# Kernel optimization log

Measured on AMD Instinct MI355X. Metric: run time of the kernel, lower is better.

The kernel has to match this reference:

```python
import math
import jax, jax.numpy as jnp
from jax import lax
import numpy as np

D_MODEL = 1024
BATCH = 4
SEQ = 8192
DEPTH = 2
DEC_BATCH = 32
DEC_SEQ = 1
PAST_LEN = 16384

D_MIX = D_MODEL
POOL_WINDOWS = (2, 4, 8, 16)
N_POOL_GROUPS = len(POOL_WINDOWS)
D_POOL = D_MIX // 4
POOL_GROUP = D_POOL // N_POOL_GROUPS
POOL_BUF = max(POOL_WINDOWS) - 1

HEAD_DIM = 64
N_ATT_HEADS = (D_MIX // 4) // HEAD_DIM
D_ATT = N_ATT_HEADS * HEAD_DIM
DILATED = ((128, 1), (512, 4), (2048, 16))
ATT_WIN = max(w for w, _ in DILATED)
ATT_BLOCK = 128
ROPE_THETA = 10000.0

D_SSM = D_MIX - D_POOL - D_ATT
SSM_HEAD_DIM = 64
N_SSM_HEADS = D_SSM // SSM_HEAD_DIM
SSM_STATE = 128
SSM_GROUPS = 2
CONV_WIDTH = 4
SSM_CHUNK = 128
D_CONV = D_SSM + 2 * SSM_GROUPS * SSM_STATE
D_IN_PROJ = D_POOL + 3 * D_ATT + D_SSM + D_CONV + N_SSM_HEADS

D_FF = ((8 * D_MODEL // 3 + 127) // 128) * 128
RMS_EPS = 1e-6


def rms_norm(x, g):
    xf = x.astype(jnp.float32)
    y = xf * lax.rsqrt(jnp.mean(xf * xf, -1, keepdims=True) + RMS_EPS)
    return (y * g.astype(jnp.float32)).astype(x.dtype)


def swiglu(x, w_gate, w_up, w_down):
    return jnp.matmul(jax.nn.silu(jnp.matmul(x, w_gate)) * jnp.matmul(x, w_up), w_down)


def rope(x, pos):
    half = x.shape[-1] // 2
    inv = ROPE_THETA ** (-jnp.arange(half, dtype=jnp.float32) / half)
    ang = pos.astype(jnp.float32)[:, None] * inv[None]
    cos = jnp.cos(ang)[None, :, None, :]
    sin = jnp.sin(ang)[None, :, None, :]
    x1, x2 = x[..., :half], x[..., half:]
    return jnp.concatenate([x1 * cos - x2 * sin, x2 * cos + x1 * sin], -1)


def split_proj(proj):
    cuts = np.cumsum([D_POOL, D_ATT, D_ATT, D_ATT, D_SSM, D_CONV]).tolist()
    return jnp.split(proj, cuts, axis=-1)


def pool_mix(u, pos, pool_w, pool_scale):
    n, L, _ = u.shape
    pad = max(POOL_WINDOWS)
    cs = jnp.pad(jnp.cumsum(u, axis=1), ((0, 0), (pad, 0), (0, 0)))
    means = []
    for g, w in enumerate(POOL_WINDOWS):
        c = cs[:, :, g * POOL_GROUP:(g + 1) * POOL_GROUP]
        s = c[:, pad:pad + L] - c[:, pad - w:pad - w + L]
        cnt = jnp.minimum(w, pos + 1).astype(jnp.float32)
        means.append(s / cnt[None, :, None])
    d = jnp.stack(means, 2) - u.reshape(n, L, N_POOL_GROUPS, POOL_GROUP)
    y = jnp.einsum('nlgc,gcd->nlgd', d, pool_w).reshape(n, L, D_POOL)
    return y * pool_scale


def dilated_branch_prompt(q, k, v, dil, n_back):
    b, S, h, e = q.shape
    L = S // dil
    nb = -(-L // ATT_BLOCK)
    Lp = nb * ATT_BLOCK

    def to_res(t):
        return jnp.pad(t.reshape(b, L, dil, h, e), ((0, 0), (0, Lp - L), (0, 0), (0, 0), (0, 0)))

    def band(t):
        tp = jnp.pad(t, ((0, 0), (ATT_BLOCK, 0), (0, 0), (0, 0), (0, 0)))
        prev = tp[:, :Lp].reshape(b, nb, ATT_BLOCK, dil, h, e)
        cur = t.reshape(b, nb, ATT_BLOCK, dil, h, e)
        return jnp.concatenate([prev, cur], 2)

    qb = to_res(q).reshape(b, nb, ATT_BLOCK, dil, h, e)
    kb, vb = band(to_res(k)), band(to_res(v))
    s = jnp.einsum('bnqrhe,bnkrhe->bnrhqk', qb, kb) / math.sqrt(e)
    i = jnp.arange(ATT_BLOCK)[:, None]
    j = jnp.arange(2 * ATT_BLOCK)[None]
    dist = ATT_BLOCK + i - j
    blk = jnp.arange(nb)[:, None, None]
    valid = (dist >= 0) & (dist <= n_back) & ((blk > 0) | (j >= ATT_BLOCK))
    s = jnp.where(valid[None, :, None, None], s, -jnp.inf)
    m = jnp.max(s, -1, keepdims=True)
    p = jnp.exp(s - m)
    l = jnp.sum(p, -1, keepdims=True)
    o = jnp.einsum('bnrhqk,bnkrhe->bnqrhe', p / l, vb)
    lse = jnp.transpose((m + jnp.log(l))[..., 0], (0, 1, 4, 2, 3))
    o = o.reshape(b, Lp, dil, h, e)[:, :L].reshape(b, S, h, e)
    lse = lse.reshape(b, Lp, dil, h)[:, :L].reshape(b, S, h)
    return o, lse


def dilated_branch_sample(q, kc, vc, dil, n_back, lb):
    T, e = q.shape[1], q.shape[-1]
    idx = lb + jnp.arange(T)[:, None] - dil * jnp.arange(n_back + 1)[None]
    valid = idx >= 0
    idx = jnp.maximum(idx, 0)
    kg, vg = kc[:, idx], vc[:, idx]
    s = jnp.einsum('nthe,ntjhe->nthj', q, kg) / math.sqrt(e)
    s = jnp.where(valid[None, :, None, :], s, -jnp.inf)
    m = jnp.max(s, -1, keepdims=True)
    p = jnp.exp(s - m)
    l = jnp.sum(p, -1, keepdims=True)
    o = jnp.einsum('nthj,ntjhe->nthe', p / l, vg)
    return o, (m + jnp.log(l))[..., 0]


def combine_by_denominator(outs, lses):
    wts = jax.nn.softmax(jnp.stack(lses, 0), axis=0)
    return jnp.einsum('gnth,gnthe->nthe', wts, jnp.stack(outs, 0))


def causal_conv(u, w, bias):
    L = u.shape[1] - (CONV_WIDTH - 1)
    return sum(u[:, t:t + L] * w[t] for t in range(CONV_WIDTH)) + bias


def split_ssm(u):
    n, L, _ = u.shape
    gn = SSM_GROUPS * SSM_STATE
    xs = u[..., :D_SSM].reshape(n, L, N_SSM_HEADS, SSM_HEAD_DIM)
    bm = u[..., D_SSM:D_SSM + gn].reshape(n, L, SSM_GROUPS, SSM_STATE)
    cm = u[..., D_SSM + gn:].reshape(n, L, SSM_GROUPS, SSM_STATE)
    return xs, bm, cm


def ssd_chunked(x, dt, a, bm, cm):
    b, S, H, P = x.shape
    G, N = bm.shape[2], bm.shape[3]
    J = H // G
    Q = SSM_CHUNK
    nc = S // Q
    xc = x.reshape(b, nc, Q, G, J, P)
    dtc = dt.reshape(b, nc, Q, G, J)
    bc = bm.reshape(b, nc, Q, G, N)
    cc = cm.reshape(b, nc, Q, G, N)
    acs = jnp.cumsum(dtc * a.reshape(G, J), axis=2)
    diff = acs[:, :, :, None] - acs[:, :, None]
    causal = jnp.tril(jnp.ones((Q, Q), bool))
    decay = jnp.exp(jnp.where(causal[:, :, None, None], diff, -jnp.inf))
    cb = jnp.einsum('bclgn,bcsgn->bclsg', cc, bc)
    mat = cb[..., None] * decay * dtc[:, :, None]
    y_diag = jnp.einsum('bclsgj,bcsgjp->bclgjp', mat, xc)
    decay_end = jnp.exp(acs[:, :, -1:] - acs)
    states = jnp.einsum('bclgn,bclgj,bclgjp->bcgjpn', bc, decay_end * dtc, xc)
    chunk_decay = jnp.exp(acs[:, :, -1])

    def step(h, inp):
        st, dec = inp
        return dec[..., None, None] * h + st, h

    h0 = jnp.zeros((b, G, J, P, N), x.dtype)
    h_last, h_prev = lax.scan(step, h0, (jnp.moveaxis(states, 1, 0), jnp.moveaxis(chunk_decay, 1, 0)))
    h_prev = jnp.moveaxis(h_prev, 0, 1)
    y_off = jnp.einsum('bclgn,bcgjpn,bclgj->bclgjp', cc, h_prev, jnp.exp(acs))
    return (y_diag + y_off).reshape(b, S, H, P), h_last.reshape(b, H, P, N)


def ssd_recurrent(x, dt, a, bm, cm, h0):
    J = x.shape[2] // bm.shape[2]
    bh = jnp.repeat(bm, J, axis=2)
    ch = jnp.repeat(cm, J, axis=2)

    def step(h, inp):
        xt, dtt, bt, ct = inp
        h = jnp.exp(dtt * a)[..., None, None] * h + (dtt[..., None] * xt)[..., None] * bt[:, :, None, :]
        return h, jnp.einsum('nhpk,nhk->nhp', h, ct)

    h_last, ys = lax.scan(step, h0, tuple(jnp.moveaxis(t, 1, 0) for t in (x, dt, bh, ch)))
    return jnp.moveaxis(ys, 0, 1), h_last


def ssm_gate_norm(y, xs, z, d_skip, ssm_norm):
    n, L = xs.shape[:2]
    y = (y + d_skip[:, None] * xs).reshape(n, L, D_SSM) * jax.nn.silu(z)
    yg = y.reshape(n, L, SSM_GROUPS, D_SSM // SSM_GROUPS)
    yg = yg * lax.rsqrt(jnp.mean(yg * yg, -1, keepdims=True) + RMS_EPS)
    return yg.reshape(n, L, D_SSM) * ssm_norm


def mixer_prompt(hn, w_in, pool_w, pool_scale, conv_w, conv_b, dt_bias, a_log, d_skip, ssm_norm, w_out):
    n, L, _ = hn.shape
    xa, q, k, v, z, xbc, dtr = split_proj(jnp.matmul(hn, w_in).astype(jnp.float32))
    pos = jnp.arange(L)
    ya = pool_mix(xa, pos, pool_w, pool_scale)
    q = rope(q.reshape(n, L, N_ATT_HEADS, HEAD_DIM), pos)
    k = rope(k.reshape(n, L, N_ATT_HEADS, HEAD_DIM), pos)
    v = v.reshape(n, L, N_ATT_HEADS, HEAD_DIM)
    outs, lses = [], []
    for win, dil in DILATED:
        o, lse = dilated_branch_prompt(q, k, v, dil, win // dil)
        outs.append(o)
        lses.append(lse)
    yb = combine_by_denominator(outs, lses).reshape(n, L, D_ATT)
    u = jax.nn.silu(causal_conv(jnp.pad(xbc, ((0, 0), (CONV_WIDTH - 1, 0), (0, 0))), conv_w, conv_b))
    xs, bm, cm = split_ssm(u)
    dt = jax.nn.softplus(dtr + dt_bias)
    y, h_last = ssd_chunked(xs, dt, -jnp.exp(a_log.astype(jnp.float32)), bm, cm)
    yc = ssm_gate_norm(y, xs, z, d_skip, ssm_norm)
    out = jnp.matmul(jnp.concatenate([ya, yb, yc], -1).astype(hn.dtype), w_out)
    wb = min(ATT_WIN, L)
    return out, (xa[:, -POOL_BUF:], k[:, -wb:], v[:, -wb:], xbc[:, -(CONV_WIDTH - 1):], h_last)


def mixer_sample(hn, c_pool, c_k, c_v, s_conv, s_ssm, w_in, pool_w, pool_scale, conv_w, conv_b,
                 dt_bias, a_log, d_skip, ssm_norm, w_out):
    n, T, _ = hn.shape
    f32 = jnp.float32
    xa, q, k, v, z, xbc, dtr = split_proj(jnp.matmul(hn, w_in).astype(f32))
    pos = PAST_LEN + jnp.arange(T)
    xa_cat = jnp.concatenate([c_pool.astype(f32), xa], 1)
    pos_cat = PAST_LEN - POOL_BUF + jnp.arange(POOL_BUF + T)
    ya = pool_mix(xa_cat, pos_cat, pool_w, pool_scale)[:, POOL_BUF:]
    q = rope(q.reshape(n, T, N_ATT_HEADS, HEAD_DIM), pos)
    k = rope(k.reshape(n, T, N_ATT_HEADS, HEAD_DIM), pos)
    v = v.reshape(n, T, N_ATT_HEADS, HEAD_DIM)
    lb = c_k.shape[1]
    kc = jnp.concatenate([c_k.astype(f32), k], 1)
    vc = jnp.concatenate([c_v.astype(f32), v], 1)
    outs, lses = [], []
    for win, dil in DILATED:
        o, lse = dilated_branch_sample(q, kc, vc, dil, win // dil, lb)
        outs.append(o)
        lses.append(lse)
    yb = combine_by_denominator(outs, lses).reshape(n, T, D_ATT)
# ... rest of the reference not shown
```

## Files before the change

kernel.hip:

```cpp
#include <hip/hip_runtime.h>
#include <hip/hip_cooperative_groups.h>
#include <cstdio>
#include <cstdint>
namespace cg = cooperative_groups;

typedef unsigned short bf16_t;
typedef short bf16x8 __attribute__((ext_vector_type(8)));
typedef float f32x4 __attribute__((ext_vector_type(4)));

#define NT 512
constexpr int MP = 32768;
constexpr int MS = 32;
constexpr int MTOK = MP + MS;
constexpr int MPAD = 33024;
constexpr int DM = 1024, DFF = 2816, NPROJ = 2560, WINLD = 2568;
constexpr float EPS = 1e-6f;

constexpr size_t SZ_WGU = 5632ull * 1024 * 2, SZ_WD = 1024ull * 2816 * 2, SZ_WIN = 2560ull * 1024 * 2, SZ_WOUT = 1024ull * 1024 * 2;
constexpr size_t OFF_WGU1 = 0, OFF_WD1 = OFF_WGU1 + SZ_WGU, OFF_WIN = OFF_WD1 + SZ_WD, OFF_WOUT = OFF_WIN + SZ_WIN,
                 OFF_WGU2 = OFF_WOUT + SZ_WOUT, OFF_WD2 = OFF_WGU2 + SZ_WGU, LAYER_W = OFF_WD2 + SZ_WD;
constexpr size_t WS_XB = 2 * LAYER_W;
constexpr size_t WS_HB = WS_XB + (size_t)MPAD * 1024 * 2;
constexpr size_t WS_CAT = WS_HB + (size_t)MPAD * 2816 * 2;
constexpr size_t WS_OG = WS_CAT + (size_t)MPAD * 1024 * 2;
// ... 353 lines not shown
#pragma unroll
        for (int ks = 0; ks < NKS; ++ks) {
            const int k0 = w * kw + ks * 32 + fq * 8;
            a0[ks] = *(const bf16x8*)(A + (size_t)fr * lda + k0); a1[ks] = *(const bf16x8*)(A + (size_t)(16 + fr) * lda + k0);
            b0[ks] = *(const bf16x8*)(Bt + (size_t)(brow0 + fr) * K + k0);
            if (NB == 2) b1[ks] = *(const bf16x8*)(Bt + (size_t)(brow1 + fr) * K + k0);
        }
#pragma unroll
        for (int ks = 0; ks < NKS; ++ks) {
            acc[0][0] = MFMA16(b0[ks], a0[ks], acc[0][0]); acc[0][1] = MFMA16(b0[ks], a1[ks], acc[0][1]);
            if (NB == 2) { acc[NB - 1][0] = MFMA16(b1[ks], a0[ks], acc[NB - 1][0]); acc[NB - 1][1] = MFMA16(b1[ks], a1[ks], acc[NB - 1][1]); }
        }
    }
    if (RS) {
#pragma unroll
        for (int rr = 0; rr < 4; ++rr) { const float ss = wave_sum(rsv[rr]); if (lane == 0) rsd[w * 4 + rr] = rsqrtf(ss * (1.f / 1024.f) + EPS); }
    }
#pragma unroll
    for (int nb = 0; nb < NB; ++nb)
#pragma unroll
        for (int mt = 0; mt < 2; ++mt) { float4 v; v.x = acc[nb][mt][0]; v.y = acc[nb][mt][1]; v.z = acc[nb][mt][2]; v.w = acc[nb][mt][3];
            *(float4*)(red + (((w * NB + nb) * 2 + mt) * 64 + lane) * 4) = v; }
    __syncthreads();
    {
        const int mt = tid >> 8, ln = (tid >> 2) & 63, jj = tid & 3;
        float v0 = 0.f, v1 = 0.f;
#pragma unroll
        for (int ww = 0; ww < 8; ++ww) {
            v0 += red[(((ww * NB + 0) * 2 + mt) * 64 + ln) * 4 + jj];
            if (NB == 2) v1 += red[(((ww * NB + NB - 1) * 2 + mt) * 64 + ln) * 4 + jj];
        }
        const float rs = RS ? rsd[mt * 16 + (ln & 15)] : 1.f;
        fin(mt * 16 + (ln & 15), (ln >> 4) * 4 + jj, v0 * rs, v1 * rs);
    }
}

struct FinGU { bf16_t* H; int c0; __device__ __forceinline__ void operator()(int m, int j, float g, float u) const { const int col = (c0 & ~31) + 8 * (j >> 2) + 4 * ((c0 >> 4) & 1) + (j & 3); H[(size_t)(MP + m) * DFF + col] = f2bf(silu(g) * u); } };
struct FinRes { bf16_t* XB; float scale; int c0; __device__ __forceinline__ void operator()(int m, int j, float v, float) const { const size_t o = (size_t)(MP + m) * DM + (c0 & ~31) + 8 * (j >> 2) + 4 * ((c0 >> 4) & 1) + (j & 3); XB[o] = f2bf(bf2f(XB[o]) + scale * v); } };
struct FinProj { bf16_t* P; int c0; __device__ __forceinline__ void operator()(int m, int j, float v, float) const { const int col = (c0 & ~31) + 8 * (j >> 2) + 4 * ((c0 >> 4) & 1) + (j & 3); P[(size_t)(MP + m) * NPROJ + col] = f2bf(v); } };

__device__ __forceinline__ void transpose_tile(const float* __restrict__ src, int ldn, int K, int k0, int c0, bf16_t* __restrict__ dst, int drow0, const float* __restrict__ gk, bool perm) {
    SMEM_DECL;
    float* tile = (float*)smem;
    const int tid = otid();
    __syncthreads();
    {
        float4 v[8];
#pragma unroll
        for (int r = 0; r < 8; ++r) { const int id = tid + r * NT, k = id >> 4, n4 = (id & 15) * 4; v[r] = *(const float4*)(src + (size_t)(k0 + k) * ldn + c0 + n4); }
#pragma unroll
        for (int r = 0; r < 8; ++r) { const int id = tid + r * NT, k = id >> 4, n4 = (id & 15) * 4; const float gs = gk ? gk[k0 + k] : 1.f;
            float* t = tile + k * 65 + n4; t[0] = v[r].x * gs; t[1] = v[r].y * gs; t[2] = v[r].z * gs; t[3] = v[r].w * gs; }
    }
    __syncthreads();
#pragma unroll
    for (int r = 0; r < 4; ++r) {
        const int id = tid + r * NT, a = id & 3, n16 = (id >> 2) & 15, rest = id >> 6, n = (rest & 3) * 16 + n16, kc = (rest >> 2) * 4 + a;
        const int c32 = n & 31, nd = perm ? (n & ~31) + 16 * ((c32 >> 2) & 1) + 4 * (c32 >> 3) + (c32 & 3) : n;
        const float* t = tile + (8 * kc) * 65 + n;
        uint4 o; o.x = pk2(t[0], t[65]); o.y = pk2(t[130], t[195]); o.z = pk2(t[260], t[325]); o.w = pk2(t[390], t[455]);
        *(uint4*)(dst + (size_t)(drow0 + nd) * K + k0 + 8 * kc) = o;
    }
}

__device__ void weights_phase(KP p) {
    for (int it = blockIdx.x; it < 2 * 1280; it += gridDim.x) {
        const int L = it / 1280; int r = it % 1280;
        unsigned char* wb = p->ws + (size_t)L * LAYER_W;
        if (r < 528 || r >= 752) {
            const bool second = r >= 752; if (second) r -= 752;
            const float* G = (second ? p->in[I_F2G] : p->in[I_F1G]) + (size_t)L * 1024 * 2816;
            const float* U = (second ? p->in[I_F2U] : p->in[I_F1U]) + (size_t)L * 1024 * 2816;
            const float* D = (second ? p->in[I_F2D] : p->in[I_F1D]) + (size_t)L * 2816 * 1024;
            bf16_t* wgu = (bf16_t*)(wb + (second ? OFF_WGU2 : OFF_WGU1));
            bf16_t* wd = (bf16_t*)(wb + (second ? OFF_WD2 : OFF_WD1));
            if (r < 352) { const bool up = r >= 176; if (up) r -= 176; const int kt = r / 44, nt = r % 44, c0 = nt * 64;
                transpose_tile(up ? U : G, 2816, 1024, kt * 256, c0, wgu, (c0 >> 7) * 256 + (c0 & 127) + (up ? 128 : 0), (second ? p->in[I_F2N] : p->in[I_F1N]) + L * 1024, true); }
            else { r -= 352; const int kt = r / 16, nt = r % 16; transpose_tile(D, 1024, 2816, kt * 256, nt * 64, wd, nt * 64, nullptr, true); }
        } else if (r < 688) { r -= 528; const int kt = r / 40, nt = r % 40;
            transpose_tile(p->in[I_WIN] + (size_t)L * 1024 * WINLD, WINLD, 1024, kt * 256, nt * 64, (bf16_t*)(wb + OFF_WIN), nt * 64, p->in[I_MIXN] + L * 1024, true);
        } else { r -= 688; const int kt = r / 16, nt = r % 16;
            transpose_tile(p->in[I_WOUT] + (size_t)L * 1024 * 1024, 1024, 1024, kt * 256, nt * 64, (bf16_t*)(wb + OFF_WOUT), nt * 64, nullptr, true); }
    }
    for (int it = blockIdx.x; it < 2; it += gridDim.x) {
        const int L = it; bf16_t* wdt = (bf16_t*)(p->ws + WS_WDT) + (size_t)L * 16 * 1024;
        for (int e = otid(); e < 16 * 1024; e += NT) { const int h = e >> 10, k = e & 1023;
            wdt[e] = h < 8 ? f2bf(p->in[I_WIN][((size_t)L * 1024 + k) * WINLD + 2560 + h] * p->in[I_MIXN][L * 1024 + k]) : (bf16_t)0; }
    }
    __syncthreads();
}

__device__ void cache_copy_phase(KP p) {
    constexpr unsigned per = 2047u * 256u / 4u;
    constexpr unsigned total = 128u * per;
    const unsigned stride = gridDim.x * NT;
    const float* ck = p->in[I_CK]; const float* cv = p->in[I_CV]; float* out = p->out;
#define CC_IDX(j) unsigned i##j = ib + (j) * stride; i##j = i##j < total ? i##j : total - 1u; \
    const unsigned seg##j = i##j / per, e##j = i##j % per, kv##j = seg##j >> 6, ln##j = seg##j & 63u; \
    const float4* s##j = (const float4*)((kv##j ? cv : ck) + (size_t)ln##j * 2048 * 256 + 256) + e##j; \
    float4* d##j = (float4*)(out + (kv##j ? O_VS : O_KS) + (size_t)ln##j * 2048 * 256) + e##j;
    for (unsigned ib = blockIdx.x * NT + otid(); ib < total; ib += 8u * stride) {
        CC_IDX(0) CC_IDX(1) CC_IDX(2) CC_IDX(3) CC_IDX(4) CC_IDX(5) CC_IDX(6) CC_IDX(7)
        const float4 v0 = *s0, v1 = *s1, v2 = *s2, v3 = *s3, v4 = *s4, v5 = *s5, v6 = *s6, v7 = *s7;
        *d0 = v0; *d1 = v1; *d2 = v2; *d3 = v3; *d4 = v4; *d5 = v5; *d6 = v6; *d7 = v7;
    }
#undef CC_IDX
}

__device__ void copy_phase(KP p, bf16_t* XB, float* PART) {
    const int lane = otid() & 63, wave = otid() >> 6;
    const int nw = gridDim.x * 8;
    for (int row0 = blockIdx.x * 8 + wave; row0 < MTOK; row0 += 4 * nw) {
        float4 v[4][4];
#pragma unroll
        for (int r = 0; r < 4; ++r) {
            int row = row0 + r * nw; row = row < MTOK ? row : MTOK - 1;
            const float* src = row < MP ? p->in[I_XP] + (size_t)row * DM : p->in[I_XS] + (size_t)(row - MP) * DM;
#pragma unroll
            for (int i = 0; i < 4; ++i) v[r][i] = *(const float4*)(src + i * 256 + lane * 4);
        }
#pragma unroll
        for (int r = 0; r < 4; ++r) {
            int row = row0 + r * nw; row = row < MTOK ? row : MTOK - 1;
            float ss = 0.f;
#pragma unroll
            for (int i = 0; i < 4; ++i) ss += v[r][i].x * v[r][i].x + v[r][i].y * v[r][i].y + v[r][i].z * v[r][i].z + v[r][i].w * v[r][i].w;
            ss = wave_sum(ss);
#pragma unroll
            for (int i = 0; i < 4; ++i) { uint2 o; o.x = pk2(v[r][i].x, v[r][i].y); o.y = pk2(v[r][i].z, v[r][i].w); *(uint2*)(XB + (size_t)row * DM + i * 256 + lane * 4) = o; }
            if (row < MP && lane < 16) PART[(size_t)row * 16 + lane] = lane == 0 ? ss : 0.f;
        }
    }
}
__device__ void final_phase(KP p, const bf16_t* XB, float* Y) {
    const int lane = otid() & 63, wave = otid() >> 6;
    const int nw = gridDim.x * 8;
    float4 gv[4];
#pragma unroll
    for (int i = 0; i < 4; ++i) gv[i] = *(const float4*)(p->in[I_FINN] + i * 256 + lane * 4);
    for (int row0 = blockIdx.x * 8 + wave; row0 < MTOK; row0 += 4 * nw) {
        uint2 u[4][4];
#pragma unroll
        for (int r = 0; r < 4; ++r) {
            int row = row0 + r * nw; row = row < MTOK ? row : MTOK - 1;
#pragma unroll
            for (int i = 0; i < 4; ++i) u[r][i] = *(const uint2*)(XB + (size_t)row * DM + i * 256 + lane * 4);
        }
#pragma unroll
        for (int r = 0; r < 4; ++r) {
            int row = row0 + r * nw; row = row < MTOK ? row : MTOK - 1;
            float4 v[4]; float ss = 0.f;
#pragma unroll
            for (int i = 0; i < 4; ++i) { v[i] = make_float4(lo16(u[r][i].x), hi16(u[r][i].x), lo16(u[r][i].y), hi16(u[r][i].y)); ss += v[i].x * v[i].x + v[i].y * v[i].y + v[i].z * v[i].z + v[i].w * v[i].w; }
            ss = wave_sum(ss);
            const float rstd = rsqrtf(ss * (1.f / 1024.f) + EPS);
#pragma unroll
            for (int i = 0; i < 4; ++i) { float4 o; o.x = v[i].x * rstd * gv[i].x; o.y = v[i].y * rstd * gv[i].y; o.z = v[i].z * rstd * gv[i].z; o.w = v[i].w * rstd * gv[i].w;
                *(float4*)(Y + (size_t)row * DM + i * 256 + lane * 4) = o; }
        }
    }
}

__device__ void prep_phase(KP p, int L, bf16_t* PROJ, bf16_t* U, bf16_t* CAT, const bf16_t* XB, const float* PART, float* DT) {
    SMEM_DECL;
    float* PW = (float*)smem; float* XA = PW + 16384; float* Dm = XA + 31 * 256; float* CS = Dm + 4096; float* INV = CS + 1024; float* DTP = INV + 32;
    const int tid = otid(), lane = tid & 63, w = tid >> 6, fr = lane & 15, fq = lane >> 4;
    __syncthreads();
    bf16_t* PWT = (bf16_t*)PW;
    bf16_t* DmB = (bf16_t*)Dm;
    for (int i = tid; i < 16384; i += NT) { const int gg = i >> 12, c = (i >> 6) & 63, dd = i & 63; PWT[(gg * 64 + 32 * (dd >> 5) + 16 * ((dd >> 2) & 1) + 4 * ((dd >> 3) & 3) + (dd & 3)) * 72 + c] = f2bf(p->in[I_POOLW][L * 16384 + i]); }
// ... 62 lines not shown
                const int dtile = (w & 1) * 2 + dq;
                r[dq] = (f32x4){0.f, 0.f, 0.f, 0.f};
#pragma unroll
                for (int ks = 0; ks < 2; ++ks) {
                    const bf16x8 pf = *(const bf16x8*)(PWT + (g * 64 + 16 * dtile + fr) * 72 + ks * 32 + fq * 8);
                    const bf16x8 qf = *(const bf16x8*)(DmB + fr * 264 + g * 64 + ks * 32 + fq * 8);
                    r[dq] = MFMA16(pf, qf, r[dq]);
                }
            }
            const int o = g * 64 + 32 * (w & 1) + fq * 8;
            const float4 p0 = *(const float4*)(p->in[I_POOLSC] + L * 256 + o), p1 = *(const float4*)(p->in[I_POOLSC] + L * 256 + o + 4);
            uint4 ov; ov.x = pk2(r[0][0] * p0.x, r[0][1] * p0.y); ov.y = pk2(r[0][2] * p0.z, r[0][3] * p0.w);
            ov.z = pk2(r[1][0] * p1.x, r[1][1] * p1.y); ov.w = pk2(r[1][2] * p1.z, r[1][3] * p1.w);
            *(uint4*)(CAT + (size_t)(token0 + fr) * DM + o) = ov;
        }
        {
            const int t = t0 + r_tk;
            const float x1[8] = {lo16(rxa.x), hi16(rxa.x), lo16(rxa.y), hi16(rxa.y), lo16(rxa.z), hi16(rxa.z), lo16(rxa.w), hi16(rxa.w)};
            const float x2[8] = {lo16(rxb.x), hi16(rxb.x), lo16(rxb.y), hi16(rxb.y), lo16(rxb.z), hi16(rxb.z), lo16(rxb.w), hi16(rxb.w)};
            float r1[8], r2[8];
            const float sc = r_qk == 0 ? 0.125f : 1.f;
#pragma unroll
            for (int e = 0; e < 8; e += 2) {
                const float4 cs = *(const float4*)(CS + (r_tk * 32 + r_i0 + e) * 2);
                r1[e] = (x1[e] * cs.x - x2[e] * cs.y) * sc; r2[e] = (x2[e] * cs.x + x1[e] * cs.y) * sc;
                r1[e + 1] = (x1[e + 1] * cs.z - x2[e + 1] * cs.w) * sc; r2[e + 1] = (x2[e + 1] * cs.z + x1[e + 1] * cs.w) * sc;
            }
            uint4 o1, o2;
            o1.x = pk2(r1[0], r1[1]); o1.y = pk2(r1[2], r1[3]); o1.z = pk2(r1[4], r1[5]); o1.w = pk2(r1[6], r1[7]);
            o2.x = pk2(r2[0], r2[1]); o2.y = pk2(r2[2], r2[3]); o2.z = pk2(r2[4], r2[5]); o2.w = pk2(r2[6], r2[7]);
            *(uint4*)rbase = o1; *(uint4*)(rbase + 32) = o2;
            if (r_qk == 1 && t >= 6144) {
                float* kp = out + O_KP + (((size_t)(L * 4 + b) * 2048 + (t - 6144)) * 4 + r_h) * 64 + r_i0;
                *(float4*)kp = make_float4(r1[0], r1[1], r1[2], r1[3]); *(float4*)(kp + 4) = make_float4(r1[4], r1[5], r1[6], r1[7]);
                *(float4*)(kp + 32) = make_float4(r2[0], r2[1], r2[2], r2[3]); *(float4*)(kp + 36) = make_float4(r2[4], r2[5], r2[6], r2[7]);
            }
        }
        if (t0 >= 6144) {
            const int tk = tid >> 5, cc = (tid & 31) * 8, t = t0 + tk;
            float* vp = out + O_VP + ((size_t)(L * 4 + b) * 2048 + (t - 6144)) * 256 + cc;
            *(float4*)vp = make_float4(lo16(vld.x), hi16(vld.x), lo16(vld.y), hi16(vld.y)); *(float4*)(vp + 4) = make_float4(lo16(vld.z), hi16(vld.z), lo16(vld.w), hi16(vld.w));
        }
        {
            float wv[4][8], bv[8];
            { const float4 b0 = *(const float4*)(p->in[I_CONVB] + L * 1024 + c0), b1 = *(const float4*)(p->in[I_CONVB] + L * 1024 + c0 + 4);
              bv[0] = b0.x; bv[1] = b0.y; bv[2] = b0.z; bv[3] = b0.w; bv[4] = b1.x; bv[5] = b1.y; bv[6] = b1.z; bv[7] = b1.w; }
#pragma unroll
            for (int tau = 0; tau < 4; ++tau) {
                const float* cw = p->in[I_CONVW] + (size_t)(L * 4 + tau) * 1024 + c0;
                const float4 w0 = *(const float4*)cw, w1 = *(const float4*)(cw + 4);
                wv[tau][0] = w0.x; wv[tau][1] = w0.y; wv[tau][2] = w0.z; wv[tau][3] = w0.w; wv[tau][4] = w1.x; wv[tau][5] = w1.y; wv[tau][6] = w1.z; wv[tau][7] = w1.w;
            }
            float acc[4][8];
#pragma unroll
            for (int it = 0; it < 4; ++it)
#pragma unroll
                for (int e = 0; e < 8; ++e) acc[it][e] = bv[e];
#pragma unroll
            for (int rr = 0; rr < 7; ++rr) {
                const float xf[8] = {lo16(xr[rr].x), hi16(xr[rr].x), lo16(xr[rr].y), hi16(xr[rr].y), lo16(xr[rr].z), hi16(xr[rr].z), lo16(xr[rr].w), hi16(xr[rr].w)};
#pragma unroll
                for (int it = 0; it < 4; ++it) {
                    const int tau = rr - it;
                    if (tau >= 0 && tau < 4) {
#pragma unroll
                        for (int e = 0; e < 8; ++e) acc[it][e] += xf[e] * wv[tau][e];
                    }
                }
            }
#pragma unroll
            for (int it = 0; it < 4; ++it) {
                const int tk = q4 * 4 + it, t = t0 + tk;
                uint4 o; o.x = pk2(silu(acc[it][0]), silu(acc[it][1])); o.y = pk2(silu(acc[it][2]), silu(acc[it][3]));
                o.z = pk2(silu(acc[it][4]), silu(acc[it][5])); o.w = pk2(silu(acc[it][6]), silu(acc[it][7]));
                *(uint4*)(U + (size_t)(token0 + tk) * DM + c0) = o;
                if (t >= 8189) { float* cp = out + O_CONVP + ((size_t)(L * 4 + b) * 3 + (t - 8189)) * 1024 + c0; const uint4 xv = xr[it + 3];
                    *(float4*)cp = make_float4(lo16(xv.x), hi16(xv.x), lo16(xv.y), hi16(xv.y)); *(float4*)(cp + 4) = make_float4(lo16(xv.z), hi16(xv.z), lo16(xv.w), hi16(xv.w)); }
            }
        }
        __syncthreads();
    }
}

__device__ void prep_sample_item(KP p, int L, int n, bf16_t* PROJ, bf16_t* U, bf16_t* CAT, const bf16_t* XB, float* DT) {
    SMEM_DECL;
    float* dsm = (float*)smem;
    const int tid = otid();
    const size_t row = MP + n;
    float* out = p->out;
    const int ln = L * 32 + n;
    __syncthreads();
    {
        const int lane = tid & 63, h = tid >> 6;
        const bf16_t* wdt = (const bf16_t*)(p->ws + WS_WDT) + (size_t)L * 16 * 1024 + h * 1024;
        float d = 0.f, ss = 0.f;
#pragma unroll
        for (int i = 0; i < 16; ++i) { const int k = i * 64 + lane; const float xf = bf2f(XB[row * DM + k]); ss += xf * xf; d += xf * bf2f(wdt[k]); }
        d = wave_sum(d); ss = wave_sum(ss);
        if (lane == 0) { const float x = d * rsqrtf(ss * (1.f / 1024.f) + EPS) + p->in[I_DTB][L * 8 + h]; DT[row * 8 + h] = x > 20.f ? x : log1pf(__expf(x)); }
    }
    __syncthreads();
    if (tid < 256) {
        const int ch = tid, g = ch >> 6, w = 2 << g;
        const float* cp = p->in[I_CPOOL] + (size_t)ln * 15 * 256;
        const float xn = bf2f(PROJ[row * NPROJ + ch]);
        float cpr[15];
#pragma unroll
        for (int i = 1; i < 16; ++i) cpr[i - 1] = cp[(15 - i) * 256 + ch];
        float sum = xn;
#pragma unroll
        for (int i = 1; i < 16; ++i) sum += (i < w) ? cpr[i - 1] : 0.f;
        dsm[ch] = sum / (float)w - xn;
        float* ps = out + O_POOLS + (size_t)ln * 15 * 256;
        float cpv[14];
#pragma unroll
        for (int j = 0; j < 14; ++j) cpv[j] = cp[(j + 1) * 256 + ch];
#pragma unroll
        for (int j = 0; j < 14; ++j) ps[j * 256 + ch] = cpv[j];
        ps[14 * 256 + ch] = xn;
    }
    __syncthreads();
    if (tid < 256) {
        const int o = tid, g = o >> 6, dout = o & 63;
        const float* pw = p->in[I_POOLW] + (size_t)(L * 4 + g) * 4096;
        float acc = 0.f;
#pragma unroll 32
        for (int c = 0; c < 64; ++c) acc += dsm[g * 64 + c] * pw[c * 64 + dout];
        CAT[row * DM + o] = f2bf(acc * p->in[I_POOLSC][L * 256 + o]);
        const int qk = tid >> 7, h = (tid >> 5) & 3, i = tid & 31;
        const float inv = rope_inv(i);
        float c, s; rope_cs(16384.f * inv, c, s);
        bf16_t* base = PROJ + row * NPROJ + 256 + qk * 256 + h * 64;
        const float x1 = bf2f(base[i]), x2 = bf2f(base[i + 32]);
        float r1 = x1 * c - x2 * s, r2 = x2 * c + x1 * s;
        if (qk == 0) { r1 *= 0.125f; r2 *= 0.125f; }
        base[i] = f2bf(r1); base[i + 32] = f2bf(r2);
        if (qk == 1) { float* ks = out + O_KS + (((size_t)ln * 2048 + 2047) * 4 + h) * 64; ks[i] = r1; ks[i + 32] = r2; }
        out[O_VS + ((size_t)ln * 2048 + 2047) * 256 + tid] = bf2f(PROJ[row * NPROJ + 768 + tid]);
    }
    for (int c = tid; c < 1024; c += NT) {
        const float* sc = p->in[I_SCONV] + (size_t)ln * 3 * 1024;
        const float* cw = p->in[I_CONVW] + (size_t)L * 4 * 1024;
        const float xnew = bf2f(PROJ[row * NPROJ + 1536 + c]);
        const float s0 = sc[c], s1 = sc[1024 + c], s2 = sc[2048 + c];
        const float acc = p->in[I_CONVB][L * 1024 + c] + s0 * cw[c] + s1 * cw[1024 + c] + s2 * cw[2048 + c] + xnew * cw[3072 + c];
        U[row * DM + c] = f2bf(silu(acc));
        float* cs = out + O_CONVS + (size_t)ln * 3 * 1024;
        cs[c] = s1; cs[1024 + c] = s2; cs[2048 + c] = xnew;
    }
    __syncthreads();
}

struct AttnPf { uint4 k[4], v[4]; bf16x8 q[2]; };
__device__ __forceinline__ void attn_decode(int a, int& b, int& h, int& br, int& dsh, int& r, int& n) {
    const int bh = a / 192, rem = a % 192, idx = rem & 63; br = rem >> 6;
    b = bh >> 2; h = bh & 3; dsh = br * 2; const int nb = 64 >> dsh; r = idx / nb; n = idx % nb;
}
__device__ __forceinline__ void attn_load(int a, const bf16_t* PROJ, int tid, AttnPf& pf) {
    int b, h, br, dsh, r, n; attn_decode(a, b, h, br, dsh, r, n);
    const int lane = tid & 63, w = tid >> 6, fr = lane & 15, fq = lane >> 4;
#pragma unroll
    for (int it = 0; it < 4; ++it) {
        const int id = tid + it * NT, rowk = id >> 3, ch = id & 7, lk = (n - 1) * 128 + rowk;
        pf.k[it] = zero4();
        if (lk >= 0) pf.k[it] = *(const uint4*)(PROJ + (size_t)(b * 8192 + (lk << dsh) + r) * NPROJ + 512 + h * 64 + ch * 8);
    }
#pragma unroll
    for (int it = 0; it < 4; ++it) {
        const int id = tid + it * NT, key = id & 255, ch = id >> 8, lk = (n - 1) * 128 + key;
        pf.v[it] = zero4();
        if (lk >= 0) pf.v[it] = *(const uint4*)(PROJ + (size_t)(b * 8192 + (lk << dsh) + r) * NPROJ + 768 + h * 64 + ch * 8);
    }
    const int qi = 16 * w + fr, lq = n * 128 + qi;
    const size_t tq = (size_t)b * 8192 + ((size_t)lq << dsh) + r;
#pragma unroll
    for (int ks = 0; ks < 2; ++ks) pf.q[ks] = *(const bf16x8*)(PROJ + tq * NPROJ + 256 + h * 64 + ks * 32 + fq * 8);
}
__device__ void attn_items(int a0, int astep, const bf16_t* PROJ, bf16_t* OG, float* LSE) {
    SMEM_DECL;
    bf16_t* Ks = (bf16_t*)smem;
    bf16_t* Vt = (bf16_t*)(smem + 272 * 144);
    const int tid = otid(), lane = tid & 63, w = tid >> 6, fr = lane & 15, fq = lane >> 4;
    AttnPf pf;
    if (a0 < 3072) attn_load(a0, PROJ, tid, pf);
#pragma unroll 1
    for (int a = a0; a < 3072; a += astep) {
        int b, h, br, dsh, r, n; attn_decode(a, b, h, br, dsh, r, n);
        LDS_BARRIER();
#pragma unroll
        for (int it = 0; it < 4; ++it) { const int id = tid + it * NT, rowk = id >> 3, ch = id & 7; *(uint4*)(Ks + rowk * 72 + ch * 8) = pf.k[it]; }
        if (tid < 128) { const uint4 z = zero4(); *(uint4*)(Ks + (256 + (tid >> 3)) * 72 + (tid & 7) * 8) = z; }
#pragma unroll
        for (int it = 0; it < 4; ++it) {
            const int id = tid + it * NT, key = id & 255, ch = id >> 8; const uint4 v = pf.v[it];
            bf16_t* d = Vt + (32 * (ch >> 2) + 4 * (ch & 3)) * 280 + key;
            d[0] = (bf16_t)(v.x & 0xffff); d[280] = (bf16_t)(v.x >> 16); d[560] = (bf16_t)(v.y & 0xffff); d[840] = (bf16_t)(v.y >> 16);
            d[16 * 280] = (bf16_t)(v.z & 0xffff); d[17 * 280] = (bf16_t)(v.z >> 16); d[18 * 280] = (bf16_t)(v.w & 0xffff); d[19 * 280] = (bf16_t)(v.w >> 16);
        }
        { const int d = tid >> 3, kk = (tid & 7) * 2; *(unsigned*)(Vt + d * 280 + 256 + kk) = 0u; }
        const bf16x8 qf0 = pf.q[0], qf1 = pf.q[1];
        if (a + astep < 3072) attn_load(a + astep, PROJ, tid, pf);
        LDS_BARRIER();
        const int qi = 16 * w + fr, lq = n * 128 + qi;
        const size_t tq = (size_t)b * 8192 + ((size_t)lq << dsh) + r;
        f32x4 s[10];
#pragma unroll
        for (int t = 0; t < 10; ++t) {
            s[t] = (f32x4){0.f, 0.f, 0.f, 0.f};
            const bf16x8 kf0 = *(const bf16x8*)(Ks + (16 * (w + t) + fr) * 72 + fq * 8);
            const bf16x8 kf1 = *(const bf16x8*)(Ks + (16 * (w + t) + fr) * 72 + 32 + fq * 8);
            s[t] = MFMA16(kf0, qf0, s[t]); s[t] = MFMA16(kf1, qf1, s[t]);
        }
        float mx = -INFINITY;
#pragma unroll
        for (int t = 0; t < 10; ++t)
#pragma unroll
            for (int jj = 0; jj < 4; ++jj) {
                const int key = 16 * (w + t) + fq * 4 + jj, dist = 128 + qi - key;
                const bool valid = (dist >= 0) && (dist <= 128) && (key < 256) && (n > 0 || key >= 128);
                const float sv = valid ? s[t][jj] : -INFINITY;
                s[t][jj] = sv; mx = fmaxf(mx, sv);
            }
// ... 238 lines not shown
#pragma unroll
        for (int pt = 0; pt < 4; ++pt) yy[pt] = yy[pt] * ea;
#pragma unroll
        for (int ks = 0; ks < 4; ++ks)
            if (2 * ks <= w) {
                const bf16x8 qf = *(const bf16x8*)(Mb + (16 * w + fr) * 136 + ks * 32 + fq * 8);
#pragma unroll
                for (int pt = 0; pt < 4; ++pt) { const bf16x8 pf = *(const bf16x8*)(XT + (16 * pt + fr) * 136 + ks * 32 + fq * 8); yy[pt] = MFMA16(pf, qf, yy[pt]); }
            }
        const float dsk = p->in[I_DSKIP][L * 8 + h];
#pragma unroll
        for (int a2 = 0; a2 < 2; ++a2) {
            const int ch = h * 64 + 32 * a2 + fq * 8;
            const uint4 xq = xvc[a2], zq = zvc[a2];
            const float xs[8] = {lo16(xq.x), hi16(xq.x), lo16(xq.y), hi16(xq.y), lo16(xq.z), hi16(xq.z), lo16(xq.w), hi16(xq.w)};
            const float zs[8] = {lo16(zq.x), hi16(zq.x), lo16(zq.y), hi16(zq.y), lo16(zq.z), hi16(zq.z), lo16(zq.w), hi16(zq.w)};
            float v[8];
#pragma unroll
            for (int e = 0; e < 8; ++e) { v[e] = (yy[2 * a2 + (e >> 2)][e & 3] + dsk * xs[e]) * silu(zs[e]); ssq += v[e] * v[e]; }
            uint4 o; o.x = pk2(v[0], v[1]); o.y = pk2(v[2], v[3]); o.z = pk2(v[4], v[5]); o.w = pk2(v[6], v[7]);
            *(uint4*)(CAT + token * DM + 512 + ch) = o;
        }
        LDS_BARRIER();
    }
#undef S3_LOAD
    asm volatile("s_waitcnt vmcnt(0)" ::: "memory");
    ssq += __shfl_xor(ssq, 16); ssq += __shfl_xor(ssq, 32);
    const float rstd = rsqrtf(ssq * (1.f / 256.f) + EPS);
    {
        uint4 vv[4][2];
#pragma unroll
        for (int j = 0; j < 4; ++j)
#pragma unroll
            for (int a2 = 0; a2 < 2; ++a2) vv[j][a2] = *(const uint4*)(CAT + token * DM + 512 + (g * 4 + j) * 64 + 32 * a2 + fq * 8);
#pragma unroll
        for (int j = 0; j < 4; ++j)
#pragma unroll
            for (int a2 = 0; a2 < 2; ++a2) {
                const int ch = (g * 4 + j) * 64 + 32 * a2 + fq * 8;
                const float4 n0 = *(const float4*)(p->in[I_SSMN] + L * 512 + ch), n1 = *(const float4*)(p->in[I_SSMN] + L * 512 + ch + 4);
                const uint4 v = vv[j][a2];
                uint4 o; o.x = pk2(lo16(v.x) * rstd * n0.x, hi16(v.x) * rstd * n0.y); o.y = pk2(lo16(v.y) * rstd * n0.z, hi16(v.y) * rstd * n0.w);
                o.z = pk2(lo16(v.z) * rstd * n1.x, hi16(v.z) * rstd * n1.y); o.w = pk2(lo16(v.w) * rstd * n1.z, hi16(v.w) * rstd * n1.w);
                *(uint4*)(CAT + token * DM + 512 + ch) = o;
            }
    }
}

__device__ void sample_attn_item(KP p, int L, int item, const bf16_t* PROJ, bf16_t* CAT) {
    SMEM_DECL;
    float* qs = (float*)smem; float* kn = qs + 64; float* vn = kn + 64; float* sc = vn + 64; float* red = sc + 512; float* part = red + 32;
    const int tid = otid(), lane = tid & 63, w = tid >> 6;
    const int n = item >> 2, h = item & 3;
    const size_t row = MP + n; const int ln = L * 32 + n;
    __syncthreads();
    if (tid < 64) { qs[tid] = bf2f(PROJ[row * NPROJ + 256 + h * 64 + tid]); kn[tid] = bf2f(PROJ[row * NPROJ + 512 + h * 64 + tid]); vn[tid] = bf2f(PROJ[row * NPROJ + 768 + h * 64 + tid]); }
    __syncthreads();
    const float* ck = p->in[I_CK] + (size_t)ln * 2048 * 256 + h * 64;
    const float* cv = p->in[I_CV] + (size_t)ln * 2048 * 256 + h * 64;
    float s = -INFINITY;
    if (tid < 387) {
        const int gg = tid / 129, j = tid % 129;
        s = 0.f;
        if (j == 0) { for (int d = 0; d < 64; ++d) s += qs[d] * kn[d]; }
        else { const float* kr = ck + (size_t)(2048 - (j << (2 * gg))) * 256;
#pragma unroll
            for (int d = 0; d < 64; d += 4) { const float4 kv = *(const float4*)(kr + d); s += qs[d] * kv.x + qs[d + 1] * kv.y + qs[d + 2] * kv.z + qs[d + 3] * kv.w; } }
    }
    const float wm = wave_max(s);
    if (lane == 0) red[w] = wm;
    __syncthreads();
    float mx = red[0];
#pragma unroll
    for (int i = 1; i < 8; ++i) mx = fmaxf(mx, red[i]);
    const float pv = (tid < 387) ? __expf(s - mx) : 0.f;
    sc[tid] = pv;
    const float wsum = wave_sum(pv);
    if (lane == 0) red[8 + w] = wsum;
    __syncthreads();
    float tot = 0.f;
#pragma unroll
    for (int i = 0; i < 8; ++i) tot += red[8 + i];
    {
        const int d = lane;
        float o = 0.f;
#pragma unroll 1
        for (int k0 = 0; k0 < 49; k0 += 7) {
            float vv[7], pp[7];
#pragma unroll
            for (int i = 0; i < 7; ++i) {
                const int e = w + 8 * (k0 + i);
                pp[i] = 0.f; vv[i] = 0.f;
                if (e < 387) { const int gg = e / 129, j = e % 129; pp[i] = sc[e];
                    vv[i] = (j == 0) ? vn[d] : cv[(size_t)(2048 - (j << (2 * gg))) * 256 + d]; }
            }
#pragma unroll
            for (int i = 0; i < 7; ++i) o += pp[i] * vv[i];
        }
        part[w * 64 + d] = o;
    }
    __syncthreads();
    if (tid < 64) {
        float o = 0.f;
#pragma unroll
        for (int i = 0; i < 8; ++i) o += part[i * 64 + tid];
        CAT[row * DM + 256 + h * 64 + tid] = f2bf(o / tot);
    }
}

__device__ void sample_ssd_item(KP p, int L, int n, const bf16_t* PROJ, const bf16_t* U, const float* DT, bf16_t* CAT) {
    SMEM_DECL;
    float* us = (float*)smem; float* zs = us + 1024; float* ys = zs + 512; float* red = ys + 512;
    const int tid = otid(), lane = tid & 63, w = tid >> 6;
    const size_t row = MP + n; const int ln = L * 32 + n;
    __syncthreads();
    for (int i = tid; i < 1024; i += NT) us[i] = bf2f(U[row * DM + i]);
    zs[tid] = bf2f(PROJ[row * NPROJ + 1024 + tid]);
    __syncthreads();
    {
        const int h = w, g = h >> 2;
        const float dt = DT[row * 8 + h], a = -__expf(p->in[I_ALOG][L * 8 + h]), dec = __expf(dt * a);
        const float B0 = us[512 + g * 128 + 2 * lane], B1 = us[512 + g * 128 + 2 * lane + 1], C0 = us[768 + g * 128 + 2 * lane], C1 = us[768 + g * 128 + 2 * lane + 1];
        const float* h0 = p->in[I_SSSM] + ((size_t)ln * 8 + h) * 64 * 128;
        float* hs = p->out + O_SSMS + ((size_t)ln * 8 + h) * 64 * 128;
#pragma unroll 1
        for (int r0 = 0; r0 < 64; r0 += 16) {
            float2 hv[16];
#pragma unroll
            for (int i = 0; i < 16; ++i) hv[i] = *(const float2*)(h0 + (r0 + i) * 128 + 2 * lane);
#pragma unroll
            for (int i = 0; i < 16; ++i) {
                const int rr = r0 + i;
                const float x = us[h * 64 + rr];
                float2 hn; hn.x = dec * hv[i].x + dt * x * B0; hn.y = dec * hv[i].y + dt * x * B1;
                *(float2*)(hs + rr * 128 + 2 * lane) = hn;
                const float part = wave_sum(hn.x * C0 + hn.y * C1);
                if (lane == 0) ys[h * 64 + rr] = part;
            }
        }
    }
    __syncthreads();
    {
        const int ch = tid, gch = ch >> 8;
        const float v = (ys[ch] + p->in[I_DSKIP][L * 8 + (ch >> 6)] * us[ch]) * silu(zs[ch]);
        const float part = wave_sum(v * v);
        if (lane == 0) red[w] = part;
        __syncthreads();
        const float tot = red[gch * 4] + red[gch * 4 + 1] + red[gch * 4 + 2] + red[gch * 4 + 3];
        const float rstd = rsqrtf(tot * (1.f / 256.f) + EPS);
        CAT[row * DM + 512 + ch] = f2bf(v * rstd * p->in[I_SSMN][L * 512 + ch]);
    }
}


#define XB_TMO      128
#define XB_XCNT(j)  (256  + 64 * (j))
#define XB_XSUB(j)  (1280 + 64 * (j))
#define XB_XGEN(j)  (2304 + 64 * (j))
#define XB_TOP      3328
#define XB_TOPGEN   3392
#define XCD_BAR_WORDS 3456
#define XB_SPIN_CAP (1u << 18)
__device__ __forceinline__ unsigned xb_ld(unsigned* p)              { return __hip_atomic_load(p, __ATOMIC_RELAXED, __HIP_MEMORY_SCOPE_AGENT); }
__device__ __forceinline__ unsigned xb_add(unsigned* p, unsigned v) { return __hip_atomic_fetch_add(p, v, __ATOMIC_RELAXED, __HIP_MEMORY_SCOPE_AGENT); }
__device__ __forceinline__ unsigned xb_xcc_id() { return (unsigned)__builtin_amdgcn_s_getreg((3 << 11) | 20) & 0xFu; }
#define XB_SPIN(cond, bar) do { unsigned _sp = 0; while (cond) { __builtin_amdgcn_s_sleep(1); \
    if ((++_sp & 255u) == 0u) { if (xb_ld(&(bar)[XB_TMO])) break; if (_sp > XB_SPIN_CAP) { atomicAdd(&(bar)[XB_TMO], 1u); break; } } } } while (0)
struct XcdBarrier { unsigned* bar; unsigned x; volatile LAS unsigned* st; };
__device__ __forceinline__ XcdBarrier xcd_barrier_post(unsigned* bar, volatile LAS unsigned* st) {
    XcdBarrier b; b.bar = bar; b.x = xb_xcc_id(); b.st = st;
    if (__builtin_amdgcn_workitem_id_x() == 0) (void)xb_add(&bar[XB_XCNT(b.x)], 1u);
    return b;
}
__device__ __forceinline__ void xcd_barrier_complete(unsigned* bar, unsigned x, unsigned& nloc, unsigned& nx) {
    const unsigned G = gridDim.x * gridDim.y * gridDim.z;
    unsigned sum, cnt, mine, sp = 0u;
    for (;;) {
        sum = 0u; cnt = 0u; mine = 0u;
#pragma unroll
        for (unsigned j = 0; j < 16; ++j) { const unsigned c = xb_ld(&bar[XB_XCNT(j)]); sum += c; cnt += (c > 0u) ? 1u : 0u; mine = (j == x) ? c : mine; }
        if (sum == G) break;
        __builtin_amdgcn_s_sleep(1);
        if ((++sp & 255u) == 0u) { if (xb_ld(&bar[XB_TMO])) break; if (sp > XB_SPIN_CAP) { atomicAdd(&bar[XB_TMO], 1u); break; } }
    }
    nloc = mine > 0u ? mine : 1u; nx = cnt > 0u ? cnt : 1u;
}
__device__ __forceinline__ void xcd_barrier(const XcdBarrier& b) {
    asm volatile("s_waitcnt vmcnt(0)" ::: "memory");
    __syncthreads();
    if (__builtin_amdgcn_workitem_id_x() == 0) {
        unsigned* bar = b.bar;
        __builtin_amdgcn_s_waitcnt(0);
        unsigned nloc = b.st[0], nx = b.st[1];
        if (nloc == 0u) { xcd_barrier_complete(bar, b.x, nloc, nx); b.st[0] = nloc; b.st[1] = nx; }
        const unsigned old = xb_add(&bar[XB_XSUB(b.x)], 1u);
        const unsigned gen = old / nloc;
        if (old + 1u == (gen + 1u) * nloc) {
            __builtin_amdgcn_fence(__ATOMIC_RELEASE, "agent");
            asm volatile("s_waitcnt vmcnt(0)" ::: "memory");
            const unsigned og = xb_add(&bar[XB_TOP], 1u);
            const unsigned tg = og / nx;
            if (og + 1u == (tg + 1u) * nx) xb_add(&bar[XB_TOPGEN], 1u);
            else XB_SPIN(xb_ld(&bar[XB_TOPGEN]) == tg, bar);
            __builtin_amdgcn_fence(__ATOMIC_ACQUIRE, "agent");
            xb_add(&bar[XB_XGEN(b.x)], 1u);
            asm volatile("s_waitcnt vmcnt(0)" ::: "memory");
        } else {
            XB_SPIN(xb_ld(&bar[XB_XGEN(b.x)]) == gen, bar);
            __builtin_amdgcn_fence(__ATOMIC_ACQUIRE, "agent");
            asm volatile("s_waitcnt vmcnt(0)" ::: "memory");
        }
    }
    __syncthreads();
}

#ifndef PHMASK
#define PHMASK 0xFFFFF
#endif
constexpr int PH_PER_LAYER = 10, NPHASE = 1 + 2 * PH_PER_LAYER + 1;

__global__ void __launch_bounds__(NT, 2) mega(Params pv, int ph_lo, int ph_hi) {
    cg::grid_group grid = cg::this_grid();
    XcdBarrier xb;
    {
        SMEM_DECL;
        volatile LAS unsigned* st = (volatile LAS unsigned*)((LAS unsigned char*)smem + 131072);
        if (__builtin_amdgcn_workitem_id_x() < 4) st[__builtin_amdgcn_workitem_id_x()] = 0u;
        __syncthreads();
        xb = xcd_barrier_post((unsigned*)(pv.ws + WS_BAR), st);
    }
    for (int ph = ph_lo; ph < ph_hi; ++ph) {
        if (ph == ph_lo + 1) grid.sync();
        else if (ph > ph_lo) xcd_barrier(xb);
        KP p = opaque_kp();
        unsigned char* ws = p->ws;
        bf16_t* XB = (bf16_t*)(ws + WS_XB); bf16_t* Ub = (bf16_t*)p->out;
        bf16_t* HB = (bf16_t*)(ws + WS_HB); bf16_t* PROJ = HB;
        bf16_t* CAT = (bf16_t*)(ws + WS_CAT);
        bf16_t* OG = (bf16_t*)(ws + WS_OG);
        float* LSE = (float*)(ws + WS_LSE);
        float* ST = (float*)(ws + WS_ST);
        float* DEC = (float*)(ws + WS_DEC);
        float* DT = (float*)(ws + WS_DT);
        float* X = p->out;
        float* PART = (float*)(ws + WS_PART);
        if (ph == 0) {
            weights_phase(p);
            cache_copy_phase(p);
            copy_phase(p, XB, PART);
            continue;
        }
        if (ph == NPHASE - 1) { final_phase(p, XB, X); continue; }
        const int L = (ph - 1) / PH_PER_LAYER, q = (ph - 1) % PH_PER_LAYER;
        unsigned char* wb = ws + (size_t)L * LAYER_W;
        const bf16_t* XBs = XB + (size_t)MP * DM; const bf16_t* Xs = XBs;
#ifndef REPMASK
#define REPMASK 0
#endif
        for (int rep = 0; rep < 1 + ((REPMASK >> q) & 1); ++rep)
        switch (q) {
        case 0: case 8: { EpiGU e{HB, PART}; const bf16_t* W = (const bf16_t*)(wb + (q == 0 ? OFF_WGU1 : OFF_WGU2)); gemm_phase_cont(XB, W, 1024, MP / 256, 22, e);
            for (int t = blockIdx.x; t < 176; t += gridDim.x) { const int c0 = t * 16, r0 = (c0 >> 7) * 256 + (c0 & 127); FinGU f{HB, c0}; skinny_task<2, true, 4>(XBs, DM, W, 1024, r0, r0 + 128, Xs, f); } } break;
        case 1: case 9: { EpiRes e{XB, PART, 0.5f}; const bf16_t* W = (const bf16_t*)(wb + (q == 1 ? OFF_WD1 : OFF_WD2)); gemm_phase_cont(HB, W, 2816, MP / 256, 4, e);
            for (int t = blockIdx.x; t < 64; t += gridDim.x) { FinRes f{XB, 0.5f, t * 16}; skinny_task<1, false, 11>(HB + (size_t)MP * DFF, DFF, W, 2816, t * 16, 0, nullptr, f); } } break;
        case 2: { EpiProj e{PROJ, NPROJ, PART}; const bf16_t* W = (const bf16_t*)(wb + OFF_WIN); gemm_phase_cont(XB, W, 1024, MP / 256, 10, e);
            for (int t = blockIdx.x; t < 160; t += gridDim.x) { FinProj f{PROJ, t * 16}; skinny_task<1, true, 4>(XBs, DM, W, 1024, t * 16, 0, Xs, f); } } break;
        case 3:
            prep_phase(p, L, PROJ, Ub, CAT, XB, PART, DT);
            for (int it = blockIdx.x; it < MS; it += gridDim.x) prep_sample_item(p, L, it, PROJ, Ub, CAT, XB, DT);
            break;
        case 4:
            {
                int it = blockIdx.x;
                for (; it < 160 + 512; it += gridDim.x) {
                    if (it < 128) sample_attn_item(p, L, it, PROJ, CAT);
                    else if (it < 160) sample_ssd_item(p, L, it - 128, PROJ, Ub, DT, CAT);
                    else s1_item(p, L, it - 160, Ub, DT, ST, DEC);
                }
                attn_items(it - 160 - 512, gridDim.x, PROJ, OG, LSE);
            }
            break;
        case 5: scan_phase(p, L, ST, DEC); break;
        case 6:
            for (int it = blockIdx.x; it < 1024; it += gridDim.x) {
                if (it < 512) s3_item(p, L, it, Ub, PROJ, DT, ST, CAT);
                else combine_item(it - 512, OG, LSE, CAT);
            }
            break;
        case 7: { EpiRes e{XB, PART, 1.0f}; const bf16_t* W = (const bf16_t*)(wb + OFF_WOUT); gemm_phase_cont(CAT, W, 1024, MP / 256, 4, e);
            for (int t = blockIdx.x; t < 64; t += gridDim.x) { FinRes f{XB, 1.0f, t * 16}; skinny_task<1, false, 4>(CAT + (size_t)MP * DM, DM, W, 1024, t * 16, 0, nullptr, f); } } break;
        }
    }
}

constexpr int LDS_BYTES = 131072 + 64 + 4096 + 2048;

extern "C" void kernel_launch(void* const* d_in, const int* in_sizes, int n_in, void* d_out, int out_size, void* d_ws, size_t ws_size, hipStream_t stream) {
    static int grid = 0;
    if (grid == 0) {
        if (n_in != 27 || (size_t)out_size != O_END || ws_size < WS_END) {
            fprintf(stderr, "kernel_launch: unexpected shapes n_in %d out %d ws %zu (need %zu)\n", n_in, out_size, ws_size, (size_t)WS_END); grid = -1; return; }
        int dev = 0, cus = 0, per_cu = 0;
        hipGetDevice(&dev);
        hipDeviceGetAttribute(&cus, hipDeviceAttributeMultiprocessorCount, dev);
        if (hipFuncSetAttribute((const void*)mega, hipFuncAttributeMaxDynamicSharedMemorySize, LDS_BYTES) != hipSuccess) { fprintf(stderr, "hipFuncSetAttribute failed\n"); grid = -1; return; }
        hipOccupancyMaxActiveBlocksPerMultiprocessor(&per_cu, (const void*)mega, NT, LDS_BYTES);
        if (per_cu < 1) { fprintf(stderr, "occupancy query says %d blocks/CU\n", per_cu); per_cu = 1; }
        (void)hipGetLastError();
        grid = cus;
    }
    if (grid < 0) return;
    if (hipMemsetAsync((char*)d_ws + WS_BAR, 0, 16384, stream) != hipSuccess) { fprintf(stderr, "memset failed\n"); return; }
    Params p{};
    for (int i = 0; i < 27; ++i) p.in[i] = (const float*)d_in[i];
    p.out = (float*)d_out; p.ws = (unsigned char*)d_ws;
    int lo = 0, hi = NPHASE;
    void* args[] = {&p, &lo, &hi};
    hipError_t e = hipLaunchCooperativeKernel((const void*)mega, dim3(grid), dim3(NT), args, LDS_BYTES, stream);
    if (e != hipSuccess) fprintf(stderr, "cooperative launch failed: %s (grid %d)\n", hipGetErrorString(e), grid);
}
```

Measured before the change: 3.536 ms.

## Spread decode-path prep and attention items across more blocks and threads

```diff
diff --git a/kernel.hip b/kernel.hip
--- a/kernel.hip
+++ b/kernel.hip
@@ -459,10 +459,9 @@
         } else { r -= 688; const int kt = r / 16, nt = r % 16;
             transpose_tile(p->in[I_WOUT] + (size_t)L * 1024 * 1024, 1024, 1024, kt * 256, nt * 64, (bf16_t*)(wb + OFF_WOUT), nt * 64, nullptr, true); }
     }
-    for (int it = blockIdx.x; it < 2; it += gridDim.x) {
-        const int L = it; bf16_t* wdt = (bf16_t*)(p->ws + WS_WDT) + (size_t)L * 16 * 1024;
-        for (int e = otid(); e < 16 * 1024; e += NT) { const int h = e >> 10, k = e & 1023;
-            wdt[e] = h < 8 ? f2bf(p->in[I_WIN][((size_t)L * 1024 + k) * WINLD + 2560 + h] * p->in[I_MIXN][L * 1024 + k]) : (bf16_t)0; }
+    for (int e = blockIdx.x * NT + otid(); e < 2 * 16 * 1024; e += gridDim.x * NT) {
+        const int L = e >> 14, h = (e >> 10) & 15, k = e & 1023;
+        ((bf16_t*)(p->ws + WS_WDT))[e] = h < 8 ? f2bf(p->in[I_WIN][((size_t)L * 1024 + k) * WINLD + 2560 + h] * p->in[I_MIXN][L * 1024 + k]) : (bf16_t)0;
     }
     __syncthreads();
 }
@@ -691,7 +690,8 @@
     }
 }
 
-__device__ void prep_sample_item(KP p, int L, int n, bf16_t* PROJ, bf16_t* U, bf16_t* CAT, const bf16_t* XB, float* DT) {
+__device__ void prep_sample_item(KP p, int L, int item, bf16_t* PROJ, bf16_t* U, bf16_t* CAT, const bf16_t* XB, float* DT) {
+    const int n = item >> 2, part = item & 3;
     SMEM_DECL;
     float* dsm = (float*)smem;
     const int tid = otid();
@@ -699,7 +699,7 @@
     float* out = p->out;
     const int ln = L * 32 + n;
     __syncthreads();
-    {
+    if (part == 0) {
         const int lane = tid & 63, h = tid >> 6;
         const bf16_t* wdt = (const bf16_t*)(p->ws + WS_WDT) + (size_t)L * 16 * 1024 + h * 1024;
         float d = 0.f, ss = 0.f;
@@ -708,7 +708,7 @@
         d = wave_sum(d); ss = wave_sum(ss);
         if (lane == 0) { const float x = d * rsqrtf(ss * (1.f / 1024.f) + EPS) + p->in[I_DTB][L * 8 + h]; DT[row * 8 + h] = x > 20.f ? x : log1pf(__expf(x)); }
     }
-    __syncthreads();
+    if (part == 1) {
     if (tid < 256) {
         const int ch = tid, g = ch >> 6, w = 2 << g;
         const float* cp = p->in[I_CPOOL] + (size_t)ln * 15 * 256;
@@ -736,6 +736,9 @@
 #pragma unroll 32
         for (int c = 0; c < 64; ++c) acc += dsm[g * 64 + c] * pw[c * 64 + dout];
         CAT[row * DM + o] = f2bf(acc * p->in[I_POOLSC][L * 256 + o]);
+    }
+    }
+    if (part == 2 && tid < 256) {
         const int qk = tid >> 7, h = (tid >> 5) & 3, i = tid & 31;
         const float inv = rope_inv(i);
         float c, s; rope_cs(16384.f * inv, c, s);
@@ -747,6 +750,7 @@
         if (qk == 1) { float* ks = out + O_KS + (((size_t)ln * 2048 + 2047) * 4 + h) * 64; ks[i] = r1; ks[i + 32] = r2; }
         out[O_VS + ((size_t)ln * 2048 + 2047) * 256 + tid] = bf2f(PROJ[row * NPROJ + 768 + tid]);
     }
+    if (part == 3)
     for (int c = tid; c < 1024; c += NT) {
         const float* sc = p->in[I_SCONV] + (size_t)ln * 3 * 1024;
         const float* cw = p->in[I_CONVW] + (size_t)L * 4 * 1024;
@@ -1151,28 +1155,25 @@
 #pragma unroll
     for (int i = 0; i < 8; ++i) tot += red[8 + i];
     {
-        const int d = lane;
-        float o = 0.f;
-#pragma unroll 1
-        for (int k0 = 0; k0 < 49; k0 += 7) {
-            float vv[7], pp[7];
-#pragma unroll
-            for (int i = 0; i < 7; ++i) {
-                const int e = w + 8 * (k0 + i);
-                pp[i] = 0.f; vv[i] = 0.f;
-                if (e < 387) { const int gg = e / 129, j = e % 129; pp[i] = sc[e];
-                    vv[i] = (j == 0) ? vn[d] : cv[(size_t)(2048 - (j << (2 * gg))) * 256 + d]; }
-            }
-#pragma unroll
-            for (int i = 0; i < 7; ++i) o += pp[i] * vv[i];
-        }
-        part[w * 64 + d] = o;
+        const int eg = tid >> 4, d4 = (tid & 15) * 4;
+        float4 vv[13]; float pp[13];
+#pragma unroll
+        for (int i = 0; i < 13; ++i) {
+            const int e = eg + 32 * i;
+            pp[i] = 0.f; vv[i] = make_float4(0.f, 0.f, 0.f, 0.f);
+            if (e < 387) { const int gg = e / 129, j = e % 129; pp[i] = sc[e];
+                vv[i] = (j == 0) ? *(const float4*)(vn + d4) : *(const float4*)(cv + (size_t)(2048 - (j << (2 * gg))) * 256 + d4); }
+        }
+        float4 o = make_float4(0.f, 0.f, 0.f, 0.f);
+#pragma unroll
+        for (int i = 0; i < 13; ++i) { o.x += pp[i] * vv[i].x; o.y += pp[i] * vv[i].y; o.z += pp[i] * vv[i].z; o.w += pp[i] * vv[i].w; }
+        *(float4*)(part + eg * 64 + d4) = o;
     }
     __syncthreads();
     if (tid < 64) {
         float o = 0.f;
 #pragma unroll
-        for (int i = 0; i < 8; ++i) o += part[i * 64 + tid];
+        for (int i = 0; i < 32; ++i) o += part[i * 64 + tid];
         CAT[row * DM + 256 + h * 64 + tid] = f2bf(o / tot);
     }
 }
@@ -1193,12 +1194,12 @@
         const float* h0 = p->in[I_SSSM] + ((size_t)ln * 8 + h) * 64 * 128;
         float* hs = p->out + O_SSMS + ((size_t)ln * 8 + h) * 64 * 128;
 #pragma unroll 1
-        for (int r0 = 0; r0 < 64; r0 += 16) {
-            float2 hv[16];
-#pragma unroll
-            for (int i = 0; i < 16; ++i) hv[i] = *(const float2*)(h0 + (r0 + i) * 128 + 2 * lane);
-#pragma unroll
-            for (int i = 0; i < 16; ++i) {
+        for (int r0 = 0; r0 < 64; r0 += 32) {
+            float2 hv[32];
+#pragma unroll
+            for (int i = 0; i < 32; ++i) hv[i] = *(const float2*)(h0 + (r0 + i) * 128 + 2 * lane);
+#pragma unroll
+            for (int i = 0; i < 32; ++i) {
                 const int rr = r0 + i;
                 const float x = us[h * 64 + rr];
                 float2 hn; hn.x = dec * hv[i].x + dt * x * B0; hn.y = dec * hv[i].y + dt * x * B1;
@@ -1336,7 +1337,7 @@
             for (int t = blockIdx.x; t < 160; t += gridDim.x) { FinProj f{PROJ, t * 16}; skinny_task<1, true, 4>(XBs, DM, W, 1024, t * 16, 0, Xs, f); } } break;
         case 3:
             prep_phase(p, L, PROJ, Ub, CAT, XB, PART, DT);
-            for (int it = blockIdx.x; it < MS; it += gridDim.x) prep_sample_item(p, L, it, PROJ, Ub, CAT, XB, DT);
+            for (int it = blockIdx.x; it < 4 * MS; it += gridDim.x) prep_sample_item(p, L, it, PROJ, Ub, CAT, XB, DT);
             break;
         case 4:
             {
```

Result: no change. 3.534 ms (-0.0%).
